# Kernel optimization log

Hardware: AMD Instinct MI355X
Metric: run time of the kernel (lower is better)

Reference implementation:

```python
"""Bidirectional hybrid encoder trunk: DEPTH post-norm (DeepNorm) layers, each with
parallel head groups (2-D neighbourhood attention heads + chunked spatial-gating heads)
sharing one combined input projection and one output projection, followed by a
hierarchical (top-1 group, top-2 expert) mixture of SwiGLU experts.

Inputs : x (BATCH, SEQ, D_MODEL) float32 plus per-layer stacked parameters (leading DEPTH axis).
Output : (BATCH, SEQ, D_MODEL).
"""
import jax, jax.numpy as jnp
from jax import lax
import numpy as np

D_MODEL = 1024
BATCH = 4
SEQ = 4096
DEPTH = 4

GRID_W = 64
NA_HEADS = 8
NA_HEAD_DIM = 64
NA_WIN_ROWS = 8
NA_WIN_COLS = 16
D_NA = NA_HEADS * NA_HEAD_DIM
SGU_GROUPS = 8
SGU_GROUP_DIM = 64
SGU_CHUNK = 128
D_SGU = SGU_GROUPS * SGU_GROUP_DIM
D_MIX = D_NA + D_SGU
D_IN = 3 * D_NA + 2 * D_SGU
MOE_GROUPS = 4
MOE_EXPERTS_PER_GROUP = 4
MOE_EXPERTS = MOE_GROUPS * MOE_EXPERTS_PER_GROUP
MOE_TOP_K = 2
D_EXPERT = 256
DEEPNORM_ALPHA = (2 * DEPTH) ** 0.25
DEEPNORM_BETA = (8 * DEPTH) ** -0.25
LN_EPS = 1e-5


def layer_norm(x, g, b):
    xf = x.astype(jnp.float32)
    mu = jnp.mean(xf, axis=-1, keepdims=True)
    xc = xf - mu
    var = jnp.mean(jnp.square(xc), axis=-1, keepdims=True)
    y = xc * lax.rsqrt(var + LN_EPS) * g.astype(jnp.float32) + b.astype(jnp.float32)
    return y.astype(x.dtype)


def rms_norm(x, g):
    xf = x.astype(jnp.float32)
    y = xf * lax.rsqrt(jnp.mean(jnp.square(xf), axis=-1, keepdims=True) + LN_EPS)
    return (y * g.astype(jnp.float32)).astype(x.dtype)


def neighbourhood_attention(q, k, v, rel_bias):
    """q, k, v: (B, T, H, Dh) (q pre-scaled); rel_bias: (H, 2*NA_WIN_ROWS-1, 2*NA_WIN_COLS-1).
    Each token at grid (r, c) attends to a kh x kw window of grid neighbours, the window
    clamped inside the grid. Keys/values are gathered per query grid row (64 queries)."""
    B, T, H, Dh = q.shape
    rows = T // GRID_W
    kh = min(NA_WIN_ROWS, rows)
    kw = NA_WIN_COLS
    qg = q.reshape(B, rows, GRID_W, H, Dh)
    kg = k.reshape(B, rows, GRID_W, H, Dh)
    vg = v.reshape(B, rows, GRID_W, H, Dh)
    cols = np.arange(GRID_W)
    col_start = np.clip(cols - kw // 2, 0, GRID_W - kw)
    col_idx = col_start[:, None] + np.arange(kw)[None, :]
    dc = jnp.asarray(col_idx - cols[:, None], jnp.int32)
    row_start = np.clip(np.arange(rows) - kh // 2, 0, rows - kh)

    def one_row(args):
        r, rs = args
        q_r = lax.dynamic_index_in_dim(qg, r, axis=1, keepdims=False)
        k_r = lax.dynamic_slice_in_dim(kg, rs, kh, axis=1)
        v_r = lax.dynamic_slice_in_dim(vg, rs, kh, axis=1)
        k_n = k_r[:, :, col_idx]
        v_n = v_r[:, :, col_idx]
        dr = rs + jnp.arange(kh, dtype=jnp.int32) - r
        bias = rel_bias[:, dr[None, :, None] + (NA_WIN_ROWS - 1),
                        dc[:, None, :] + (NA_WIN_COLS - 1)]
        s = jnp.einsum('bchd,bicjhd->bhcij', q_r, k_n)
        logits = s.astype(jnp.float32) + bias.astype(jnp.float32)
        p = jax.nn.softmax(logits.reshape(B, H, GRID_W, kh * kw), axis=-1)
        p = p.reshape(B, H, GRID_W, kh, kw).astype(v.dtype)
        return jnp.einsum('bhcij,bicjhd->bchd', p, v_n)

    out = lax.map(one_row, (jnp.arange(rows, dtype=jnp.int32),
                            jnp.asarray(row_start, jnp.int32)))
    return jnp.transpose(out, (1, 0, 2, 3, 4)).reshape(B, T, H * Dh)


def spatial_gating(u, vs, ln_g, ln_b, w_s, b_s):
    """gMLP spatial gating unit over chunks of SGU_CHUNK positions, one 128x128 position
    mixing matrix per channel group (full matrix: bidirectional).
    u, vs: (B, T, D_SGU); w_s: (G, P, P); b_s: (G, P)."""
    B, T, _ = u.shape
    n_chunks = T // SGU_CHUNK
    vg = vs.reshape(B, T, SGU_GROUPS, SGU_GROUP_DIM)
    vg = layer_norm(vg, ln_g.reshape(SGU_GROUPS, SGU_GROUP_DIM), ln_b.reshape(SGU_GROUPS, SGU_GROUP_DIM))
    vg = vg.reshape(B, n_chunks, SGU_CHUNK, SGU_GROUPS, SGU_GROUP_DIM)
    mixed = jnp.einsum('gpq,bnqgd->bnpgd', w_s, vg) + jnp.transpose(b_s)[:, :, None]
    return u * mixed.reshape(B, T, D_SGU)


def hierarchical_moe(h, w_rg, b_rg, w_re, b_re, w_gate, w_up, w_down):
    """Two-level routing: top-1 expert group (weighted by its softmax probability),
    then top-2 experts within that group (softmax over the two selected logits).
    h: (B, T, D). Experts are SwiGLU MLPs of width D_EXPERT."""
    B, T, D = h.shape
    hf = h.reshape(B * T, D)
    g_logits = (hf @ w_rg).astype(jnp.float32) + b_rg.astype(jnp.float32)
    p_group = jax.nn.softmax(g_logits, axis=-1)
    g_star = jnp.argmax(g_logits, axis=-1)
    gate_group = jnp.take_along_axis(p_group, g_star[:, None], axis=1)
    e_logits = ((hf @ w_re).astype(jnp.float32) + b_re.astype(jnp.float32)
                ).reshape(B * T, MOE_GROUPS, MOE_EXPERTS_PER_GROUP)
    e_sel = jnp.take_along_axis(e_logits, g_star[:, None, None], axis=1)[:, 0]
    top_vals, top_idx = lax.top_k(e_sel, MOE_TOP_K)
    top_w = jax.nn.softmax(top_vals, axis=-1)
    within = jnp.sum(jax.nn.one_hot(top_idx, MOE_EXPERTS_PER_GROUP, dtype=jnp.float32)
                     * top_w[..., None], axis=1)
    combine = (jax.nn.one_hot(g_star, MOE_GROUPS, dtype=jnp.float32)[:, :, None]
               * within[:, None, :] * gate_group[:, :, None]).reshape(B * T, MOE_EXPERTS)
    combine = combine.astype(h.dtype)
    y = jnp.zeros_like(hf)
    for e in range(MOE_EXPERTS):
        act = jax.nn.silu(hf @ w_gate[e]) * (hf @ w_up[e])
        y = y + combine[:, e:e + 1] * (act @ w_down[e])
    return y.reshape(B, T, D)


def setup_inputs(seed: int = 0) -> dict:
    key = jax.random.key(seed)
    ks = jax.random.split(key, 20)
    f32 = jnp.float32
    nrm = lambda k, shape, s: jax.random.normal(k, shape, f32) * s
    x = jax.random.normal(ks[0], (BATCH, SEQ, D_MODEL), f32)
    col_scale = jnp.concatenate([jnp.ones((2 * D_NA,), f32),
                                 jnp.full((D_NA,), DEEPNORM_BETA, f32),
                                 jnp.ones((2 * D_SGU,), f32)])
    w_in = nrm(ks[1], (DEPTH, D_MODEL, D_IN), D_MODEL ** -0.5) * col_scale
    w_out = nrm(ks[2], (DEPTH, D_MIX, D_MODEL), DEEPNORM_BETA * D_MIX ** -0.5)
    na_rel_bias = nrm(ks[3], (DEPTH, NA_HEADS, 2 * NA_WIN_ROWS - 1, 2 * NA_WIN_COLS - 1), 0.02)
    sgu_ln_g = 1.0 + nrm(ks[4], (DEPTH, D_SGU), 0.02)
    sgu_ln_b = nrm(ks[5], (DEPTH, D_SGU), 0.02)
    sgu_w = nrm(ks[6], (DEPTH, SGU_GROUPS, SGU_CHUNK, SGU_CHUNK), SGU_CHUNK ** -0.5)
    sgu_b = 1.0 + nrm(ks[7], (DEPTH, SGU_GROUPS, SGU_CHUNK), 0.02)
    mix_norm_g = 1.0 + nrm(ks[8], (DEPTH, D_MIX), 0.02)
    ln1_g = 1.0 + nrm(ks[9], (DEPTH, D_MODEL), 0.02)
    ln1_b = nrm(ks[10], (DEPTH, D_MODEL), 0.02)
    router_group_w = nrm(ks[11], (DEPTH, D_MODEL, MOE_GROUPS), D_MODEL ** -0.5)
    router_group_b = nrm(ks[12], (DEPTH, MOE_GROUPS), 0.01)
    router_expert_w = nrm(ks[13], (DEPTH, D_MODEL, MOE_EXPERTS), D_MODEL ** -0.5)
    router_expert_b = nrm(ks[14], (DEPTH, MOE_EXPERTS), 0.01)
    expert_w_gate = nrm(ks[15], (DEPTH, MOE_EXPERTS, D_MODEL, D_EXPERT), DEEPNORM_BETA * D_MODEL ** -0.5)
    expert_w_up = nrm(ks[16], (DEPTH, MOE_EXPERTS, D_MODEL, D_EXPERT), DEEPNORM_BETA * D_MODEL ** -0.5)
    expert_w_down = nrm(ks[17], (DEPTH, MOE_EXPERTS, D_EXPERT, D_MODEL), DEEPNORM_BETA * D_EXPERT ** -0.5)
    ln2_g = 1.0 + nrm(ks[18], (DEPTH, D_MODEL), 0.02)
    ln2_b = nrm(ks[19], (DEPTH, D_MODEL), 0.02)
    return {"x": x, "w_in": w_in, "w_out": w_out, "na_rel_bias": na_rel_bias,
            "sgu_ln_g": sgu_ln_g, "sgu_ln_b": sgu_ln_b, "sgu_w": sgu_w, "sgu_b": sgu_b,
            "mix_norm_g": mix_norm_g, "ln1_g": ln1_g, "ln1_b": ln1_b,
            "router_group_w": router_group_w, "router_group_b": router_group_b,
            "router_expert_w": router_expert_w, "router_expert_b": router_expert_b,
            "expert_w_gate": expert_w_gate, "expert_w_up": expert_w_up,
            "expert_w_down": expert_w_down, "ln2_g": ln2_g, "ln2_b": ln2_b}


def reference(x, w_in, w_out, na_rel_bias, sgu_ln_g, sgu_ln_b, sgu_w, sgu_b, mix_norm_g,
              ln1_g, ln1_b, router_group_w, router_group_b, router_expert_w, router_expert_b,
              expert_w_gate, expert_w_up, expert_w_down, ln2_g, ln2_b):
    B, T, _ = x.shape
    splits = [D_NA, 2 * D_NA, 3 * D_NA, 3 * D_NA + D_SGU]
    for l in range(DEPTH):
        proj = jnp.einsum('btd,de->bte', x, w_in[l])
        q, k, v, u, vs = jnp.split(proj, splits, axis=-1)
        q = q.reshape(B, T, NA_HEADS, NA_HEAD_DIM) * (NA_HEAD_DIM ** -0.5)
        k = k.reshape(B, T, NA_HEADS, NA_HEAD_DIM)
        v = v.reshape(B, T, NA_HEADS, NA_HEAD_DIM)
        a_out = neighbourhood_attention(q, k, v, na_rel_bias[l])
        s_out = spatial_gating(jax.nn.gelu(u), jax.nn.gelu(vs), sgu_ln_g[l], sgu_ln_b[l],
                               sgu_w[l], sgu_b[l])
        mixed = jnp.concatenate([rms_norm(a_out, mix_norm_g[l, :D_NA]),
                                 rms_norm(s_out, mix_norm_g[l, D_NA:])], axis=-1)
        mix_out = jnp.einsum('bte,ed->btd', mixed, w_out[l])
        x = layer_norm(DEEPNORM_ALPHA * x + mix_out, ln1_g[l], ln1_b[l])
        moe_out = hierarchical_moe(x, router_group_w[l], router_group_b[l],
                                   router_expert_w[l], router_expert_b[l],
                                   expert_w_gate[l], expert_w_up[l], expert_w_down[l])
        x = layer_norm(DEEPNORM_ALPHA * x + moe_out, ln2_g[l], ln2_b[l])
    return x
```

## Files before the change

### kernel.hip

```cpp
#include <hip/hip_runtime.h>
#include <hip/hip_cooperative_groups.h>
#include <stdint.h>
#include <cstdio>
namespace cg = cooperative_groups;

#ifndef MEGA
#define MEGA 1
#endif
#define DUP_PH 0

typedef unsigned short bf16_t;
typedef short bf16x8 __attribute__((ext_vector_type(8)));
typedef float f32x4 __attribute__((ext_vector_type(4)));
typedef unsigned u32x4 __attribute__((ext_vector_type(4)));
typedef unsigned u32x2 __attribute__((ext_vector_type(2)));

#define NTOK 16384
#define LN_EPS 1e-5f
#define ALPHA 1.681792830507429f
#define NCONV_ITEMS 3985
#define SMEM_BYTES 69632

struct Params {
  const float *x, *w_in, *w_out, *rel_bias, *sgu_ln_g, *sgu_ln_b, *sgu_w, *sgu_b, *mix_g, *ln1_g, *ln1_b,
      *rg_w, *rg_b, *re_w, *re_b, *w_gate, *w_up, *w_down, *ln2_g, *ln2_b;
  float* out;
  bf16_t *Wt_in, *Wt_out, *Wgu, *Wdn, *Wsgu, *xb, *qk, *vT, *ub, *vnT, *mixed, *act, *y, *hb;
  float *x1, *ssq, *wlist;
  bf16_t *Wr_eh, *Wr_el, *Wr_gh, *Wr_gl;
  int *counts, *list, *tokinfo;
  unsigned* bar;
  int never;
  int pad_;
};

__device__ __forceinline__ unsigned cvt_pk_bf16(float lo, float hi) {
  unsigned r; asm("v_cvt_pk_bf16_f32 %0, %1, %2" : "=v"(r) : "v"(lo), "v"(hi)); return r;
}
__device__ __forceinline__ void store_bf16x4(bf16_t* p, float a, float b, float c, float d) {
  u32x2 v; v.x = cvt_pk_bf16(a, b); v.y = cvt_pk_bf16(c, d); *(u32x2*)p = v;
}
__device__ __forceinline__ float gelu_tanh(float x) {
  float z = 0.7978845608028654f * (x + 0.044715f * x * x * x);
  return x / (1.0f + __expf(-2.0f * z));
}
__device__ __forceinline__ int otid() { int t = threadIdx.x; asm volatile("" : "+v"(t)); return t; }
__device__ __forceinline__ float silu(float x) { return x / (1.0f + __expf(-x)); }
template <int CTRL>
__device__ __forceinline__ float dpp_mov(float v) {
  return __builtin_bit_cast(float, __builtin_amdgcn_update_dpp(0, __builtin_bit_cast(int, v), CTRL, 0xf, 0xf, true));
}
__device__ __forceinline__ float row16_sum(float v) {
  v += dpp_mov<0xB1>(v); v += dpp_mov<0x4E>(v); v += dpp_mov<0x141>(v); v += dpp_mov<0x140>(v); return v;
}
__device__ __forceinline__ float wave_sum(float v) {
  v = row16_sum(v); v += __shfl_xor(v, 16); v += __shfl_xor(v, 32); return v;
}

struct NoMid { __device__ __forceinline__ void operator()(f32x4 (&)[4][4]) const {} };
struct MidScale {
  float s[4];
  __device__ __forceinline__ void operator()(f32x4 (&acc)[4][4]) const {
#pragma unroll
    for (int i = 0; i < 4; ++i)
#pragma unroll
      for (int j = 0; j < 4; ++j) acc[i][j] *= s[i];
  }
};

#define GLDS16(gptr, lptr) __builtin_amdgcn_global_load_lds((const unsigned*)(gptr), (__attribute__((address_space(3))) unsigned*)(lptr), 16, 0, 0)

template <class Mid>
__device__ __forceinline__ void gemm_main(unsigned char* smem, const bf16_t* pa0, const bf16_t* pa1, const bf16_t* pa2,
                                          const bf16_t* pa3, const bf16_t* pb0, const bf16_t* pb1, const bf16_t* pb2,
                                          const bf16_t* pb3, int nk, int kmid, bool swapped, f32x4 (&acc)[4][4],
                                          const Mid& mid) {
  const int tid = otid(), lane = tid & 63, wid = tid >> 6, wr = wid >> 1, wc = wid & 1;
  const int srow = tid >> 3;
  const int lch = ((tid & 7) ^ ((srow >> 1) & 7)) * 8 - (tid & 7) * 8;
  pa0 += lch; pa1 += lch; pa2 += lch; pa3 += lch; pb0 += lch; pb1 += lch; pb2 += lch; pb3 += lch;
  const int soff = __builtin_amdgcn_readfirstlane(wid) * 1024;
  const int qi = lane & 15, g = lane >> 4, s = qi >> 1;
  const int aside = swapped ? 16384 : 0, bside = swapped ? 0 : 16384;
  const int offA0 = aside + (wr * 64 + qi) * 128 + (((0 + g) ^ s) << 4);
  const int offA1 = aside + (wr * 64 + qi) * 128 + (((4 + g) ^ s) << 4);
  const int offB0 = bside + (wc * 64 + qi) * 128 + (((0 + g) ^ s) << 4);
  const int offB1 = bside + (wc * 64 + qi) * 128 + (((4 + g) ^ s) << 4);
  {
    unsigned char* d = smem + soff;
    GLDS16(pa0, d); GLDS16(pa1, d + 4096); GLDS16(pa2, d + 8192); GLDS16(pa3, d + 12288);
    GLDS16(pb0, d + 16384); GLDS16(pb1, d + 20480); GLDS16(pb2, d + 24576); GLDS16(pb3, d + 28672);
  }
  asm volatile("s_waitcnt vmcnt(0)" ::: "memory");
  __syncthreads();
  for (int kt = 0; kt < nk; ++kt) {
    unsigned char* buf = smem + ((kt & 1) << 15);
    if (kt + 1 < nk) {
      const int ko = (kt + 1) * 64;
      unsigned char* d = smem + (((kt + 1) & 1) << 15) + soff;
      GLDS16(pa0 + ko, d); GLDS16(pa1 + ko, d + 4096); GLDS16(pa2 + ko, d + 8192); GLDS16(pa3 + ko, d + 12288);
      GLDS16(pb0 + ko, d + 16384); GLDS16(pb1 + ko, d + 20480); GLDS16(pb2 + ko, d + 24576); GLDS16(pb3 + ko, d + 28672);
    }
    if (kt == kmid) mid(acc);
    {
      bf16x8 af0[4], bf0[4], af1[4], bf1[4];
#pragma unroll
      for (int i = 0; i < 4; ++i) af0[i] = *(const bf16x8*)(buf + offA0 + i * 2048);
#pragma unroll
      for (int j = 0; j < 4; ++j) bf0[j] = *(const bf16x8*)(buf + offB0 + j * 2048);
#pragma unroll
      for (int i = 0; i < 4; ++i) af1[i] = *(const bf16x8*)(buf + offA1 + i * 2048);
#pragma unroll
      for (int j = 0; j < 4; ++j) bf1[j] = *(const bf16x8*)(buf + offB1 + j * 2048);
      asm volatile("s_waitcnt lgkmcnt(8)" ::: "memory");
      __builtin_amdgcn_s_setprio(1);
#pragma unroll
      for (int i = 0; i < 4; ++i)
#pragma unroll
        for (int j = 0; j < 4; ++j) acc[i][j] = __builtin_amdgcn_mfma_f32_16x16x32_bf16(bf0[j], af0[i], acc[i][j], 0, 0, 0);
      asm volatile("s_waitcnt lgkmcnt(0)" ::: "memory");
#pragma unroll
      for (int i = 0; i < 4; ++i)
#pragma unroll
        for (int j = 0; j < 4; ++j) acc[i][j] = __builtin_amdgcn_mfma_f32_16x16x32_bf16(bf1[j], af1[i], acc[i][j], 0, 0, 0);
      __builtin_amdgcn_s_setprio(0);
    }
    asm volatile("s_waitcnt vmcnt(0)" ::: "memory");
    __syncthreads();
  }
}

#define ZERO_ACC(acc)                                   \
  _Pragma("unroll") for (int i_ = 0; i_ < 4; ++i_)      \
  _Pragma("unroll") for (int j_ = 0; j_ < 4; ++j_) acc[i_][j_] = (f32x4){0.f, 0.f, 0.f, 0.f};

__device__ void conv_x(const Params& p, int bid, int nblk) {
  const size_t n8 = (size_t)NTOK * 1024 / 8;
  for (size_t i = (size_t)bid * 256 + threadIdx.x; i < n8; i += (size_t)nblk * 256) {
    const float4 a = *(const float4*)(p.x + i * 8), b = *(const float4*)(p.x + i * 8 + 4);
    u32x4 v; v.x = cvt_pk_bf16(a.x, a.y); v.y = cvt_pk_bf16(a.z, a.w); v.z = cvt_pk_bf16(b.x, b.y); v.w = cvt_pk_bf16(b.z, b.w);
    *(u32x4*)(p.xb + i * 8) = v;
  }
}

__device__ void tconv_tile(float* tile, const float* src, int src_ld, const float* kscale, bf16_t* dst, int dst_ld, int rstep) {
  const int t = otid();
#pragma unroll
  for (int i = 0; i < 4; ++i) {
    const int k = (t >> 4) + 16 * i, n4 = (t & 15) * 4;
    float4 v = *(const float4*)(src + (size_t)k * src_ld + n4);
    if (kscale) { const float sc = kscale[k]; v.x *= sc; v.y *= sc; v.z *= sc; v.w *= sc; }
    float* d = tile + k * 65 + n4;
    d[0] = v.x; d[1] = v.y; d[2] = v.z; d[3] = v.w;
  }
  __syncthreads();
  {
    const int n = t >> 2, kc = (t & 3) * 16;
    float f[16];
#pragma unroll
    for (int q = 0; q < 16; ++q) f[q] = tile[(kc + q) * 65 + n];
    u32x4 v0, v1;
    v0.x = cvt_pk_bf16(f[0], f[1]); v0.y = cvt_pk_bf16(f[2], f[3]); v0.z = cvt_pk_bf16(f[4], f[5]); v0.w = cvt_pk_bf16(f[6], f[7]);
    v1.x = cvt_pk_bf16(f[8], f[9]); v1.y = cvt_pk_bf16(f[10], f[11]); v1.z = cvt_pk_bf16(f[12], f[13]); v1.w = cvt_pk_bf16(f[14], f[15]);
    bf16_t* o = dst + (size_t)((n >> 4) * rstep + (n & 15)) * dst_ld + kc;
    *(u32x4*)o = v0; *(u32x4*)(o + 8) = v1;
  }
  __syncthreads();
}

__device__ void conv_item(const Params& p, int l, int it, unsigned char* smem) {
  float* tile = (float*)smem;
  if (it < 640) {
    const int kt = it / 40, ntile = it % 40;
    tconv_tile(tile, p.w_in + (size_t)l * 1024 * 2560 + (size_t)kt * 64 * 2560 + ntile * 64, 2560, nullptr,
               p.Wt_in + (size_t)ntile * 64 * 1024 + kt * 64, 1024, 16);
  } else if (it < 896) {
    const int r = it - 640, kt = r / 16, ntile = r % 16;
    tconv_tile(tile, p.w_out + (size_t)l * 1024 * 1024 + (size_t)kt * 64 * 1024 + ntile * 64, 1024, p.mix_g + l * 1024 + kt * 64,
               p.Wt_out + (size_t)ntile * 64 * 1024 + kt * 64, 1024, 16);
  } else if (it < 2944) {
    const int r0 = it - 896, e = r0 >> 7, r = r0 & 127, which = r >> 6, r2 = r & 63, kt = r2 >> 2, ntile = r2 & 3;
    const float* src = (which ? p.w_up : p.w_gate) + (size_t)(l * 16 + e) * 1024 * 256 + (size_t)kt * 64 * 256 + ntile * 64;
    tconv_tile(tile, src, 256, nullptr, p.Wgu + (size_t)e * 512 * 1024 + (size_t)(ntile * 128 + which * 16) * 1024 + kt * 64, 1024, 32);
  } else if (it < 3968) {
    const int r0 = it - 2944, e = r0 >> 6, r = r0 & 63, kt = r >> 4, ntile = r & 15;
    tconv_tile(tile, p.w_down + (size_t)(l * 16 + e) * 256 * 1024 + (size_t)kt * 64 * 1024 + ntile * 64, 1024, nullptr,
               p.Wdn + (size_t)e * 1024 * 256 + (size_t)ntile * 64 * 256 + kt * 64, 256, 16);
  } else if (it == 3984) {
    for (int i = threadIdx.x; i < 16384; i += 256) {
      const int jj = i & 7, j = (i >> 3) & 15, g = (i >> 7) & 3, kb = i >> 9;
      const int k = 32 * kb + 8 * g + jj;
      const float we = p.re_w[(size_t)(l * 1024 + k) * 16 + j];
      const float wg = (j < 4) ? p.rg_w[(size_t)(l * 1024 + k) * 4 + j] : 0.0f;
      const unsigned eh = cvt_pk_bf16(we, 0.f) & 0xffffu, gh = cvt_pk_bf16(wg, 0.f) & 0xffffu;
      const unsigned el = cvt_pk_bf16(we - __uint_as_float(eh << 16), 0.f) & 0xffffu;
      const unsigned gl = cvt_pk_bf16(wg - __uint_as_float(gh << 16), 0.f) & 0xffffu;
      p.Wr_eh[i] = (bf16_t)eh; p.Wr_el[i] = (bf16_t)el; p.Wr_gh[i] = (bf16_t)gh; p.Wr_gl[i] = (bf16_t)gl;
    }
  } else {
    const int j = it - 3968;
    const float* src = p.sgu_w + (size_t)l * 131072 + (size_t)j * 8192 + threadIdx.x * 32;
    bf16_t* dst = p.Wsgu + (size_t)j * 8192 + threadIdx.x * 32;
#pragma unroll
    for (int q = 0; q < 4; ++q) {
      const float4 a = *(const float4*)(src + q * 8), b = *(const float4*)(src + q * 8 + 4);
      u32x4 v; v.x = cvt_pk_bf16(a.x, a.y); v.y = cvt_pk_bf16(a.z, a.w); v.z = cvt_pk_bf16(b.x, b.y); v.w = cvt_pk_bf16(b.z, b.w);
      *(u32x4*)(dst + q * 8) = v;
    }
  }
}

__device__ void p1_tile(const Params& p, int l, int t, unsigned char* smem) {
  const int x_ = t & 7, j_ = t >> 3, rd_ = j_ >> 6, lb_ = j_ & 63;
  const int mt = (rd_ < 4) ? (x_ * 16 + (rd_ & 1) * 8 + (lb_ & 7)) : (x_ * 16 + (lb_ & 15));
  const int nt = (rd_ < 4) ? ((rd_ >> 1) * 8 + (lb_ >> 3)) : (16 + (lb_ >> 4));
  const int type = nt >> 2;
  const bool swapped = (type == 2) || (type == 4);
  const int tid = otid(), lane = tid & 63, wid = tid >> 6, wr = wid >> 1, wc = wid & 1;
  const int srow = tid >> 3, sch = tid & 7, qi = lane & 15, g = lane >> 4;
  const bf16_t* A = p.xb + (size_t)(mt * 128 + srow) * 1024 + sch * 8;
  const bf16_t* B = p.Wt_in + (size_t)(nt * 128 + srow) * 1024 + sch * 8;
  f32x4 acc[4][4];
  ZERO_ACC(acc);
  gemm_main(smem, A, A + 32 * 1024, A + 64 * 1024, A + 96 * 1024, B, B + 32 * 1024, B + 64 * 1024, B + 96 * 1024, 16, -1, swapped, acc, NoMid());
  if (!swapped) {
#pragma unroll
    for (int i = 0; i < 4; ++i) {
      const int m = mt * 128 + wr * 64 + i * 16 + qi;
#pragma unroll
      for (int j = 0; j < 4; ++j) {
        const int n = nt * 128 + wc * 64 + j * 16 + 4 * g;
        f32x4 v = acc[i][j];
        if (type == 0) v *= 0.125f;
        if (type == 3) { v[0] = gelu_tanh(v[0]); v[1] = gelu_tanh(v[1]); v[2] = gelu_tanh(v[2]); v[3] = gelu_tanh(v[3]); }
        bf16_t* dst = (type == 3) ? (p.ub + (size_t)m * 512 + (n - 1536)) : (p.qk + (size_t)m * 1024 + n);
        store_bf16x4(dst, v[0], v[1], v[2], v[3]);
      }
    }
  } else {
    const int bidx = (mt * 128) >> 12, tokbase = (mt * 128) & 4095;
    bf16_t* dstb = (type == 2) ? p.vT : p.vnT;
    const int fbase = (type == 2) ? 1024 : 2048;
    if (type == 4) {
#pragma unroll
      for (int i = 0; i < 4; ++i)
#pragma unroll
        for (int j = 0; j < 4; ++j)
#pragma unroll
          for (int r = 0; r < 4; ++r) acc[i][j][r] = gelu_tanh(acc[i][j][r]);
      float gam[4], bet[4];
#pragma unroll
      for (int i = 0; i < 4; ++i) {
        const int f = nt * 128 + wr * 64 + i * 16 + qi - 2048;
        gam[i] = p.sgu_ln_g[l * 512 + f]; bet[i] = p.sgu_ln_b[l * 512 + f];
      }
#pragma unroll
      for (int j = 0; j < 4; ++j)
#pragma unroll
        for (int r = 0; r < 4; ++r) {
          float s1 = acc[0][j][r] + acc[1][j][r] + acc[2][j][r] + acc[3][j][r];
          s1 = row16_sum(s1);
          const float mu = s1 * (1.0f / 64.0f);
          float s2 = 0.f;
#pragma unroll
          for (int i = 0; i < 4; ++i) { const float d = acc[i][j][r] - mu; s2 += d * d; }
          s2 = row16_sum(s2);
          const float rstd = rsqrtf(s2 * (1.0f / 64.0f) + LN_EPS);
#pragma unroll
          for (int i = 0; i < 4; ++i) acc[i][j][r] = (acc[i][j][r] - mu) * rstd * gam[i] + bet[i];
        }
    }
#pragma unroll
    for (int i = 0; i < 4; ++i) {
      const int f = nt * 128 + wr * 64 + i * 16 + qi - fbase;
#pragma unroll
      for (int j = 0; j < 4; ++j) {
        const int tok = tokbase + wc * 64 + j * 16 + 4 * g;
        store_bf16x4(dstb + ((size_t)(bidx * 512 + f)) * 4096 + tok, acc[i][j][0], acc[i][j][1], acc[i][j][2], acc[i][j][3]);
      }
    }
  }
}

__device__ void attn_phase(const Params& p, int l, int bid, int nblk, unsigned char* smem) {
  const int tid = otid(), lane = tid & 63, w = tid >> 6, qi = lane & 15, g = lane >> 4;
  unsigned char* Kb = smem;
  unsigned char* Vb = smem + 32768;
  float* sbias = (float*)(smem + 32768 + 33792);
  const int c0 = (w == 0) ? 0 : (w == 1) ? 8 : (w == 2) ? 24 : 32;
  const int cq = 16 * w + qi, cs = min(max(cq - 8, 0), 48);
  const int krow = tid >> 3, kch = tid & 7;
  const int ksoff = krow * 128 + ((kch ^ ((krow >> 1) & 7)) << 4);
  const int vd = tid >> 5, vc = tid & 31;
  const int vsoff = vd * 528 + vc * 16;
  u32x4 st[8], st2[8];
#define ATT_ISSUE_K(it_)                                                                                              \
  do {                                                                                                                \
    const int h_ = (it_) & 7, br_ = (it_) >> 3, r_ = br_ & 63, b_ = br_ >> 6, rs_ = min(max(r_ - 4, 0), 56);          \
    const bf16_t* kg_ = p.qk + ((size_t)b_ * 4096 + rs_ * 64 + krow) * 1024 + 512 + h_ * 64 + kch * 8;                \
    _Pragma("unroll") for (int i = 0; i < 8; ++i) st[i] = *(const u32x4*)(kg_ + (size_t)(32 * i) * 1024);            \
    _Pragma("unroll") for (int i = 0; i < 8; ++i) st2[i] = *(const u32x4*)(kg_ + (size_t)(256 + 32 * i) * 1024);     \
  } while (0)
  int it = bid;
  if (it < 2048) ATT_ISSUE_K(it);
  while (it < 2048) {
    const int h = it & 7, br = it >> 3, r = br & 63, b = br >> 6;
    const int rs = min(max(r - 4, 0), 56);
    const size_t tokq = (size_t)b * 4096 + r * 64 + cq;
    const bf16_t* vg = p.vT + ((size_t)(b * 512 + h * 64 + vd)) * 4096 + rs * 64 + vc * 8;
    const float rb0 = p.rel_bias[(size_t)(l * 8 + h) * 465 + tid];
    const float rb1 = p.rel_bias[(size_t)(l * 8 + h) * 465 + min(tid + 256, 464)];
    bf16x8 qf0 = *(const bf16x8*)(p.qk + tokq * 1024 + h * 64 + g * 8);
    bf16x8 qf1 = *(const bf16x8*)(p.qk + tokq * 1024 + h * 64 + 32 + g * 8);
    __syncthreads();
    sbias[tid] = rb0;
    if (tid + 256 < 465) sbias[tid + 256] = rb1;
#pragma unroll
    for (int i = 0; i < 8; ++i) *(u32x4*)(Kb + ksoff + i * 4096) = st[i];
#pragma unroll
    for (int i = 0; i < 8; ++i) st[i] = *(const u32x4*)(vg + (size_t)(8 * i) * 4096);
    __syncthreads();
    f32x4 s[8][2];
#pragma unroll
    for (int jh = 0; jh < 2; ++jh) {
#pragma unroll
      for (int jj = 0; jj < 4; ++jj)
#pragma unroll
        for (int ch = 0; ch < 2; ++ch) {
          const int kl = jj * 64 + c0 + 16 * ch + qi;
          const int sw = (kl >> 1) & 7;
          const bf16x8 kf0 = *(const bf16x8*)(Kb + kl * 128 + (((0 + g) ^ sw) << 4));
          const bf16x8 kf1 = *(const bf16x8*)(Kb + kl * 128 + (((4 + g) ^ sw) << 4));
          f32x4 a = {0.f, 0.f, 0.f, 0.f};
          a = __builtin_amdgcn_mfma_f32_16x16x32_bf16(kf0, qf0, a, 0, 0, 0);
          a = __builtin_amdgcn_mfma_f32_16x16x32_bf16(kf1, qf1, a, 0, 0, 0);
          s[jh * 4 + jj][ch] = a;
        }
      if (jh == 0) {
        __syncthreads();
#pragma unroll
        for (int i = 0; i < 8; ++i) *(u32x4*)(Kb + ksoff + i * 4096) = st2[i];
#pragma unroll
        for (int i = 0; i < 8; ++i) st2[i] = *(const u32x4*)(vg + (size_t)(8 * i) * 4096 + 256);
        __syncthreads();
      }
    }
#pragma unroll
    for (int i = 0; i < 8; ++i) *(u32x4*)(Vb + vsoff + i * 8 * 528) = st[i];
    float mx = -1e30f;
#pragma unroll
    for (int j = 0; j < 8; ++j)
#pragma unroll
      for (int ch = 0; ch < 2; ++ch)
#pragma unroll
        for (int rg = 0; rg < 4; ++rg) {
          const int kc = c0 + 16 * ch + 4 * g + rg;
          const bool valid = (kc >= cs) && (kc < cs + 16);
          const int bidx = valid ? ((rs + j - r + 7) * 31 + (kc - cq) + 15) : 0;
          const float v = valid ? (s[j][ch][rg] + sbias[bidx]) : -1e30f;
          s[j][ch][rg] = v;
          mx = fmaxf(mx, v);
        }
    mx = fmaxf(mx, __shfl_xor(mx, 16)); mx = fmaxf(mx, __shfl_xor(mx, 32));
// ... 254 lines not shown
#pragma unroll
  for (int k = 1; k < 4; ++k) { const bool bb = gl[k] > gmax; gmax = bb ? gl[k] : gmax; gs = bb ? k : gs; }
  float psum = 0.f;
#pragma unroll
  for (int k = 0; k < 4; ++k) psum += __expf(gl[k] - gmax);
  const float gate = 1.0f / psum;
  float es[4];
#pragma unroll
  for (int k = 0; k < 4; ++k) es[k] = De[k] + p.re_b[l * 16 + 4 * g + k];
  int i0 = 0; float v0 = es[0];
#pragma unroll
  for (int k = 1; k < 4; ++k) { const bool bb = es[k] > v0; v0 = bb ? es[k] : v0; i0 = bb ? k : i0; }
  int i1 = 0; float v1 = -3.0e38f;
#pragma unroll
  for (int k = 0; k < 4; ++k) { const bool bb = (k != i0) && (es[k] > v1); v1 = bb ? es[k] : v1; i1 = bb ? k : i1; }
  const float ex = __expf(v1 - v0);
  const float tw0 = 1.0f / (1.0f + ex), tw1 = ex / (1.0f + ex);
  const bool commit = (g == gs) && (j < 8);
  const int e0 = gs * 4 + i0, e1 = gs * 4 + i1;
  int lp0 = 0, lp1 = 0;
  if (commit) { lp0 = atomicAdd(&scnt[e0], 1); lp1 = atomicAdd(&scnt[e1], 1); }
  __syncthreads();
  if (tid < 16) sbase[tid] = atomicAdd(p.counts + l * 16 + tid, scnt[tid]);
  __syncthreads();
  if (commit) {
    const int pos0 = sbase[e0] + lp0, pos1 = sbase[e1] + lp1;
    p.list[e0 * NTOK + pos0] = tok; p.wlist[e0 * NTOK + pos0] = gate * tw0;
    p.list[e1 * NTOK + pos1] = tok; p.wlist[e1 * NTOK + pos1] = gate * tw1;
    int4 ti; ti.x = e0; ti.y = pos0; ti.z = e1; ti.w = pos1;
    *(int4*)(p.tokinfo + (size_t)tok * 4) = ti;
  }
}

__device__ __forceinline__ int moe_total_mtiles(const int* cnts) {
  int tot = 0;
#pragma unroll
  for (int e = 0; e < 16; ++e) tot += (cnts[e] + 127) >> 7;
  return tot;
}
__device__ __forceinline__ void moe_find(const int* cnts, int mi, int& e_out, int& ml, int& off, int& cnt) {
  int rem = mi, o = 0; e_out = 0; ml = 0; off = 0; cnt = 1;
  bool found = false;
#pragma unroll
  for (int e = 0; e < 16; ++e) {
    const int c = cnts[e], mtl = (c + 127) >> 7;
    if (!found && rem < mtl) { found = true; e_out = e; ml = rem; off = o; cnt = c; }
    rem -= mtl; o += c;
  }
}

__device__ void p5_tile(const Params& p, int l, int t, int mtot, unsigned char* smem) {
  const int mi = (t >> 5) * 8 + (t & 7), nt = (t >> 3) & 3;
  if (mi >= mtot) return;
  int e, ml, off, cnt;
  moe_find(p.counts + l * 16, mi, e, ml, off, cnt);
  const int tid = otid(), lane = tid & 63, wid = tid >> 6, wr = wid >> 1, wc = wid & 1;
  const int srow = tid >> 3, sch = tid & 7, qi = lane & 15, g = lane >> 4;
  const bf16_t* pa[4];
#pragma unroll
  for (int i = 0; i < 4; ++i) {
    const int ridx = min(ml * 128 + srow + 32 * i, cnt - 1);
    const int tok = p.list[e * NTOK + ridx];
    pa[i] = p.xb + (size_t)tok * 1024 + sch * 8;
  }
  const bf16_t* B = p.Wgu + ((size_t)e * 512 + nt * 128 + srow) * 1024 + sch * 8;
  f32x4 acc[4][4];
  ZERO_ACC(acc);
  gemm_main(smem, pa[0], pa[1], pa[2], pa[3], B, B + 32 * 1024, B + 64 * 1024, B + 96 * 1024, 16, -1, false, acc, NoMid());
#pragma unroll
  for (int i = 0; i < 4; ++i) {
    const int rloc = ml * 128 + wr * 64 + i * 16 + qi;
    if (rloc < cnt) {
      const size_t slot = (size_t)off + rloc;
#pragma unroll
      for (int jp = 0; jp < 2; ++jp) {
        const f32x4 ga = acc[i][2 * jp], up = acc[i][2 * jp + 1];
        const int col = 64 * nt + 32 * wc + 16 * jp + 4 * g;
        store_bf16x4(p.act + slot * 256 + col, silu(ga[0]) * up[0], silu(ga[1]) * up[1], silu(ga[2]) * up[2], silu(ga[3]) * up[3]);
      }
    }
  }
}

__device__ void p6_tile(const Params& p, int l, int t, int mtot, unsigned char* smem) {
  const int mi = (t >> 6) * 8 + (t & 7), nt = (t >> 3) & 7;
  if (mi >= mtot) return;
  int e, ml, off, cnt;
  moe_find(p.counts + l * 16, mi, e, ml, off, cnt);
  const int tid = otid(), lane = tid & 63, wid = tid >> 6, wr = wid >> 1, wc = wid & 1;
  const int srow = tid >> 3, sch = tid & 7, qi = lane & 15, g = lane >> 4;
  const bf16_t* pa[4];
#pragma unroll
  for (int i = 0; i < 4; ++i) {
    const int ridx = min(ml * 128 + srow + 32 * i, cnt - 1);
    pa[i] = p.act + ((size_t)off + ridx) * 256 + sch * 8;
  }
  const bf16_t* B = p.Wdn + ((size_t)e * 1024 + nt * 128 + srow) * 256 + sch * 8;
  f32x4 acc[4][4];
  ZERO_ACC(acc);
  gemm_main(smem, pa[0], pa[1], pa[2], pa[3], B, B + 32 * 256, B + 64 * 256, B + 96 * 256, 4, -1, false, acc, NoMid());
#pragma unroll
  for (int i = 0; i < 4; ++i) {
    const int rloc = ml * 128 + wr * 64 + i * 16 + qi;
    if (rloc < cnt) {
      const float wgt = p.wlist[e * NTOK + rloc];
      const size_t slot = (size_t)off + rloc;
#pragma unroll
      for (int j = 0; j < 4; ++j) {
        const int n = nt * 128 + wc * 64 + j * 16 + 4 * g;
        store_bf16x4(p.y + slot * 1024 + n, acc[i][j][0] * wgt, acc[i][j][1] * wgt, acc[i][j][2] * wgt, acc[i][j][3] * wgt);
      }
    }
  }
}

template <int NT>
__device__ __forceinline__ void p7_tokens(const Params& p, int l, int tok0, int tstride) {
  const int lane = otid() & 63;
  int4 ti[NT];
#pragma unroll
  for (int u = 0; u < NT; ++u) ti[u] = *(const int4*)(p.tokinfo + (size_t)(tok0 + u * tstride) * 4);
  int off0[NT], off1[NT];
#pragma unroll
  for (int u = 0; u < NT; ++u) { off0[u] = 0; off1[u] = 0; }
#pragma unroll
  for (int e = 0; e < 16; ++e) {
    const int c = p.counts[l * 16 + e];
#pragma unroll
    for (int u = 0; u < NT; ++u) { if (e < ti[u].x) off0[u] += c; if (e < ti[u].z) off1[u] += c; }
  }
  float4 xr[NT][4]; u32x2 ya[NT][4], yb[NT][4];
#pragma unroll
  for (int u = 0; u < NT; ++u) {
    const int tok = tok0 + u * tstride;
    const size_t s0 = (size_t)off0[u] + ti[u].y, s1 = (size_t)off1[u] + ti[u].w;
#pragma unroll
    for (int q = 0; q < 4; ++q) {
      const int c = q * 256 + lane * 4;
      xr[u][q] = *(const float4*)(p.x1 + (size_t)tok * 1024 + c);
      ya[u][q] = *(const u32x2*)(p.y + s0 * 1024 + c);
      yb[u][q] = *(const u32x2*)(p.y + s1 * 1024 + c);
    }
  }
  float4 gg[4], bb[4];
#pragma unroll
  for (int q = 0; q < 4; ++q) {
    gg[q] = *(const float4*)(p.ln2_g + l * 1024 + q * 256 + lane * 4);
    bb[q] = *(const float4*)(p.ln2_b + l * 1024 + q * 256 + lane * 4);
  }
#pragma unroll
  for (int u = 0; u < NT; ++u) {
    const int tok = tok0 + u * tstride;
    float hv[16];
#pragma unroll
    for (int q = 0; q < 4; ++q) {
      hv[q * 4 + 0] = ALPHA * xr[u][q].x + (__uint_as_float(ya[u][q].x << 16) + __uint_as_float(yb[u][q].x << 16));
      hv[q * 4 + 1] = ALPHA * xr[u][q].y + (__uint_as_float(ya[u][q].x & 0xffff0000u) + __uint_as_float(yb[u][q].x & 0xffff0000u));
      hv[q * 4 + 2] = ALPHA * xr[u][q].z + (__uint_as_float(ya[u][q].y << 16) + __uint_as_float(yb[u][q].y << 16));
      hv[q * 4 + 3] = ALPHA * xr[u][q].w + (__uint_as_float(ya[u][q].y & 0xffff0000u) + __uint_as_float(yb[u][q].y & 0xffff0000u));
    }
    float s1s = 0.f;
#pragma unroll
    for (int c = 0; c < 16; ++c) s1s += hv[c];
    const float mu = wave_sum(s1s) * (1.0f / 1024.0f);
    float s2 = 0.f;
#pragma unroll
    for (int c = 0; c < 16; ++c) { const float d = hv[c] - mu; s2 += d * d; }
    const float rstd = rsqrtf(wave_sum(s2) * (1.0f / 1024.0f) + LN_EPS);
#pragma unroll
    for (int q = 0; q < 4; ++q) {
      const int c = q * 256 + lane * 4;
      float4 o;
      o.x = (hv[q * 4 + 0] - mu) * rstd * gg[q].x + bb[q].x; o.y = (hv[q * 4 + 1] - mu) * rstd * gg[q].y + bb[q].y;
      o.z = (hv[q * 4 + 2] - mu) * rstd * gg[q].z + bb[q].z; o.w = (hv[q * 4 + 3] - mu) * rstd * gg[q].w + bb[q].w;
      if (l == 3) *(float4*)(p.out + (size_t)tok * 1024 + c) = o;
      else store_bf16x4(p.xb + (size_t)tok * 1024 + c, o.x, o.y, o.z, o.w);
    }
  }
}

#define XB_TMO      128
#define XB_XCNT(j)  (256  + 64 * (j))
#define XB_XSUB(j)  (1280 + 64 * (j))
#define XB_XGEN(j)  (2304 + 64 * (j))
#define XB_TOP      3328
#define XB_TOPGEN   3392
#define XCD_BAR_WORDS 3456
#define XB_SPIN_CAP (1u << 22)
__device__ __forceinline__ unsigned xb_ld(unsigned* p) { return __hip_atomic_load(p, __ATOMIC_RELAXED, __HIP_MEMORY_SCOPE_AGENT); }
__device__ __forceinline__ unsigned xb_add(unsigned* p, unsigned v) { return __hip_atomic_fetch_add(p, v, __ATOMIC_RELAXED, __HIP_MEMORY_SCOPE_AGENT); }
__device__ __forceinline__ unsigned xb_xcc_id() { return (unsigned)__builtin_amdgcn_s_getreg((3 << 11) | 20) & 0xFu; }
#define XB_SPIN(cond, bar) do { unsigned _sp = 0; while (cond) { __builtin_amdgcn_s_sleep(1); \
    if ((++_sp & 255u) == 0u) { if (xb_ld(&(bar)[XB_TMO])) break; if (_sp > XB_SPIN_CAP) { atomicAdd(&(bar)[XB_TMO], 1u); break; } } } } while (0)
struct XcdBarrier { unsigned* bar; unsigned x; volatile unsigned* st; };
__device__ __forceinline__ XcdBarrier xcd_barrier_post(unsigned* bar, volatile unsigned* st) {
  XcdBarrier b; b.bar = bar; b.x = xb_xcc_id(); b.st = st;
  if (threadIdx.x == 0) (void)xb_add(&bar[XB_XCNT(b.x)], 1u);
  return b;
}
__device__ __forceinline__ void xcd_barrier_complete(unsigned* bar, unsigned x, unsigned& nloc, unsigned& nx) {
  const unsigned G = gridDim.x;
  unsigned sum, cnt, mine, sp = 0u;
  for (;;) {
    sum = 0u; cnt = 0u; mine = 0u;
#pragma unroll
    for (unsigned j = 0; j < 16; ++j) { const unsigned c = xb_ld(&bar[XB_XCNT(j)]); sum += c; cnt += (c > 0u) ? 1u : 0u; mine = (j == x) ? c : mine; }
    if (sum == G) break;
    __builtin_amdgcn_s_sleep(1);
    if ((++sp & 255u) == 0u) { if (xb_ld(&bar[XB_TMO])) break; if (sp > XB_SPIN_CAP) { atomicAdd(&bar[XB_TMO], 1u); break; } }
  }
  nloc = mine > 0u ? mine : 1u; nx = cnt > 0u ? cnt : 1u;
}
__device__ __forceinline__ void xcd_barrier(const XcdBarrier& b) {
  asm volatile("s_waitcnt vmcnt(0)" ::: "memory");
  __syncthreads();
  if (threadIdx.x == 0) {
    unsigned* bar = b.bar;
    __builtin_amdgcn_s_waitcnt(0);
    unsigned nloc = b.st[0], nx = b.st[1];
    if (nloc == 0u) { xcd_barrier_complete(bar, b.x, nloc, nx); b.st[0] = nloc; b.st[1] = nx; }
    const unsigned old = xb_add(&bar[XB_XSUB(b.x)], 1u);
    const unsigned gen = old / nloc;
    if (old + 1u == (gen + 1u) * nloc) {
      __builtin_amdgcn_fence(__ATOMIC_RELEASE, "agent");
      asm volatile("s_waitcnt vmcnt(0)" ::: "memory");
      const unsigned og = xb_add(&bar[XB_TOP], 1u);
      const unsigned tg = og / nx;
      if (og + 1u == (tg + 1u) * nx) xb_add(&bar[XB_TOPGEN], 1u);
      else XB_SPIN(xb_ld(&bar[XB_TOPGEN]) == tg, bar);
      __builtin_amdgcn_fence(__ATOMIC_ACQUIRE, "agent");
      xb_add(&bar[XB_XGEN(b.x)], 1u);
      asm volatile("s_waitcnt vmcnt(0)" ::: "memory");
    } else {
      XB_SPIN(xb_ld(&bar[XB_XGEN(b.x)]) == gen, bar);
      __builtin_amdgcn_fence(__ATOMIC_ACQUIRE, "agent");
      asm volatile("s_waitcnt vmcnt(0)" ::: "memory");
    }
  }
  __syncthreads();
}

__device__ __forceinline__ void run_phase(const Params& p, int ph, int l, int bid, int nblk, unsigned char* smem, float* sbias) {
  switch (ph) {
    case 0: {
      if (bid == 0 && threadIdx.x < 64) p.counts[threadIdx.x] = 0;
      conv_x(p, bid, nblk);
      for (int it = bid; it < NCONV_ITEMS; it += nblk) conv_item(p, 0, it, smem);
    } break;
    case 1: for (int t = bid; t < 2560; t += nblk) p1_tile(p, l, t, smem); break;
    case 2:
      attn_phase(p, l, bid, nblk, smem);
      for (int it = bid; it < 1024; it += nblk) sgu_item(p, l, it, smem);
      break;
    case 3: for (int t = bid; t < 1024; t += nblk) p3_tile(p, l, t, smem); break;
    case 4: for (int it = bid; it < NTOK / 32; it += nblk) p4_batch(p, l, it, smem); break;
    case 5: { const int mtot = moe_total_mtiles(p.counts + l * 16), nt = ((mtot + 7) >> 3) * 32; for (int t = bid; t < nt; t += nblk) p5_tile(p, l, t, mtot, smem); } break;
    case 6: { const int mtot = moe_total_mtiles(p.counts + l * 16), nt = ((mtot + 7) >> 3) * 64; for (int t = bid; t < nt; t += nblk) p6_tile(p, l, t, mtot, smem); } break;
    case 7: {
      { const int nw = nblk * 4; int tok = bid * 4 + (threadIdx.x >> 6);
        for (; tok + 3 * nw < NTOK; tok += 4 * nw) p7_tokens<4>(p, l, tok, nw);
        for (; tok < NTOK; tok += nw) p7_tokens<1>(p, l, tok, nw); }
      if (l < 3) for (int it = bid; it < NCONV_ITEMS; it += nblk) conv_item(p, l + 1, it, smem);
    } break;
  }
}

template <int PH>
__global__ void __launch_bounds__(256, 2) phase_kernel(Params p, int l) {
  __shared__ __attribute__((aligned(16))) unsigned char smem[SMEM_BYTES];
  run_phase(p, PH, l, blockIdx.x, gridDim.x, smem, (float*)smem);
}

#if MEGA
__global__ void __launch_bounds__(256, 2) mega_kernel(Params p) {
  __shared__ __attribute__((aligned(16))) unsigned char smem[SMEM_BYTES];
  __shared__ uint4 xb_words;
  float* sbias = (float*)smem;
  cg::grid_group grid = cg::this_grid();
  const int bid = blockIdx.x, nblk = gridDim.x;
  if (threadIdx.x == 0) xb_words = make_uint4(0u, 0u, 0u, 0u);
  __syncthreads();
  XcdBarrier xb = xcd_barrier_post(p.bar, (volatile unsigned*)&xb_words);
  run_phase(p, 0, 0, bid, nblk, smem, sbias);
  if (p.never) grid.sync();
  xcd_barrier(xb);
#pragma unroll 1
  for (int l = 0; l < 4; ++l) {
#pragma unroll 1
    for (int ph = 1; ph <= 7; ++ph) {
      run_phase(p, ph, l, bid, nblk, smem, sbias);
#if DUP_PH
      if (ph == DUP_PH) { xcd_barrier(xb); run_phase(p, ph, l, bid, nblk, smem, sbias); }
#endif
      if (!(l == 3 && ph == 7)) xcd_barrier(xb);
    }
  }
}
#endif

extern "C" void kernel_launch(void* const* d_in, const int* in_sizes, int n_in, void* d_out, int out_size, void* d_ws,
                              size_t ws_size, hipStream_t stream) {
  Params p{};
  p.x = (const float*)d_in[0]; p.w_in = (const float*)d_in[1]; p.w_out = (const float*)d_in[2]; p.rel_bias = (const float*)d_in[3];
  p.sgu_ln_g = (const float*)d_in[4]; p.sgu_ln_b = (const float*)d_in[5]; p.sgu_w = (const float*)d_in[6]; p.sgu_b = (const float*)d_in[7];
  p.mix_g = (const float*)d_in[8]; p.ln1_g = (const float*)d_in[9]; p.ln1_b = (const float*)d_in[10];
  p.rg_w = (const float*)d_in[11]; p.rg_b = (const float*)d_in[12]; p.re_w = (const float*)d_in[13]; p.re_b = (const float*)d_in[14];
  p.w_gate = (const float*)d_in[15]; p.w_up = (const float*)d_in[16]; p.w_down = (const float*)d_in[17];
  p.ln2_g = (const float*)d_in[18]; p.ln2_b = (const float*)d_in[19];
  p.out = (float*)d_out;
  unsigned char* w = (unsigned char*)d_ws;
  size_t o = 0;
  auto take = [&](size_t bytes) { unsigned char* r = w + o; o += (bytes + 255) & ~(size_t)255; return r; };
  p.Wt_in = (bf16_t*)take((size_t)2560 * 1024 * 2);
  p.Wt_out = (bf16_t*)take((size_t)1024 * 1024 * 2);
  p.Wgu = (bf16_t*)take((size_t)16 * 512 * 1024 * 2);
  p.Wdn = (bf16_t*)take((size_t)16 * 1024 * 256 * 2);
  p.Wsgu = (bf16_t*)take((size_t)8 * 128 * 128 * 2);
  p.xb = (bf16_t*)take((size_t)NTOK * 1024 * 2);
  p.x1 = (float*)take((size_t)NTOK * 1024 * 4);
  unsigned char* r1 = take((size_t)NTOK * 2560 * 2);
  p.qk = (bf16_t*)r1;
  p.vT = (bf16_t*)(r1 + (size_t)NTOK * 1024 * 2);
  p.ub = (bf16_t*)(r1 + (size_t)NTOK * 1536 * 2);
  p.vnT = (bf16_t*)(r1 + (size_t)NTOK * 2048 * 2);
  p.y = (bf16_t*)r1;
  p.hb = (bf16_t*)r1;
  unsigned char* r2 = take((size_t)NTOK * 1024 * 2);
  p.mixed = (bf16_t*)r2;
  p.act = (bf16_t*)r2;
  p.ssq = (float*)take((size_t)NTOK * 16 * 4);
  p.wlist = (float*)take((size_t)16 * NTOK * 4);
  p.list = (int*)take((size_t)16 * NTOK * 4);
  p.tokinfo = (int*)take((size_t)NTOK * 4 * 4);
  p.counts = (int*)take(256);
  p.Wr_eh = (bf16_t*)take(16384 * 2); p.Wr_el = (bf16_t*)take(16384 * 2);
  p.Wr_gh = (bf16_t*)take(16384 * 2); p.Wr_gl = (bf16_t*)take(16384 * 2);
  p.bar = (unsigned*)take(XCD_BAR_WORDS * 4);
#if MEGA
  static int grid_blocks = 0;
  if (!grid_blocks) {
// ... 26 lines not shown
```

Measured before the change: 2.061 ms.

## Prefetch next tile's first K-slab during epilogue in input-projection and MoE down GEMMs

Splits the GEMM prologue into a separate issue step so the first async global-to-LDS load for the next persistent tile is issued before the current tile's epilogue runs. This applies to the input-projection phase and the MoE down-projection phase. The goal is to hide per-tile load latency behind epilogue stores. The risk is an LDS race, because the next tile's first slab goes into buffer 0 while it may still be read. There is also added register pressure from carrying the next tile's pointers.

```diff
diff --git a/kernel.hip b/kernel.hip
--- a/kernel.hip
+++ b/kernel.hip
@@ -70,7 +70,17 @@
 
 #define GLDS16(gptr, lptr) __builtin_amdgcn_global_load_lds((const unsigned*)(gptr), (__attribute__((address_space(3))) unsigned*)(lptr), 16, 0, 0)
 
-template <class Mid>
+__device__ __forceinline__ void gemm_issue0(unsigned char* smem, const bf16_t* pa0, const bf16_t* pa1, const bf16_t* pa2,
+                                            const bf16_t* pa3, const bf16_t* pb0, const bf16_t* pb1, const bf16_t* pb2,
+                                            const bf16_t* pb3) {
+  const int tid = otid(), wid = tid >> 6, srow = tid >> 3;
+  const int lch = ((tid & 7) ^ ((srow >> 1) & 7)) * 8 - (tid & 7) * 8;
+  unsigned char* d = smem + __builtin_amdgcn_readfirstlane(wid) * 1024;
+  GLDS16(pa0 + lch, d); GLDS16(pa1 + lch, d + 4096); GLDS16(pa2 + lch, d + 8192); GLDS16(pa3 + lch, d + 12288);
+  GLDS16(pb0 + lch, d + 16384); GLDS16(pb1 + lch, d + 20480); GLDS16(pb2 + lch, d + 24576); GLDS16(pb3 + lch, d + 28672);
+}
+
+template <bool PRE = false, class Mid>
 __device__ __forceinline__ void gemm_main(unsigned char* smem, const bf16_t* pa0, const bf16_t* pa1, const bf16_t* pa2,
                                           const bf16_t* pa3, const bf16_t* pb0, const bf16_t* pb1, const bf16_t* pb2,
                                           const bf16_t* pb3, int nk, int kmid, bool swapped, f32x4 (&acc)[4][4],
@@ -86,7 +96,7 @@
   const int offA1 = aside + (wr * 64 + qi) * 128 + (((4 + g) ^ s) << 4);
   const int offB0 = bside + (wc * 64 + qi) * 128 + (((0 + g) ^ s) << 4);
   const int offB1 = bside + (wc * 64 + qi) * 128 + (((4 + g) ^ s) << 4);
-  {
+  if (!PRE) {
     unsigned char* d = smem + soff;
     GLDS16(pa0, d); GLDS16(pa1, d + 4096); GLDS16(pa2, d + 8192); GLDS16(pa3, d + 12288);
     GLDS16(pb0, d + 16384); GLDS16(pb1, d + 20480); GLDS16(pb2, d + 24576); GLDS16(pb3, d + 28672);
@@ -210,19 +220,16 @@
   }
 }
 
-__device__ void p1_tile(const Params& p, int l, int t, unsigned char* smem) {
+__device__ __forceinline__ void p1_decode(int t, int& mt, int& nt) {
   const int x_ = t & 7, j_ = t >> 3, rd_ = j_ >> 6, lb_ = j_ & 63;
-  const int mt = (rd_ < 4) ? (x_ * 16 + (rd_ & 1) * 8 + (lb_ & 7)) : (x_ * 16 + (lb_ & 15));
-  const int nt = (rd_ < 4) ? ((rd_ >> 1) * 8 + (lb_ >> 3)) : (16 + (lb_ >> 4));
+  mt = (rd_ < 4) ? (x_ * 16 + (rd_ & 1) * 8 + (lb_ & 7)) : (x_ * 16 + (lb_ & 15));
+  nt = (rd_ < 4) ? ((rd_ >> 1) * 8 + (lb_ >> 3)) : (16 + (lb_ >> 4));
+}
+__device__ __forceinline__ void p1_epilogue(const Params& p, int l, int mt, int nt, f32x4 (&acc)[4][4]) {
   const int type = nt >> 2;
   const bool swapped = (type == 2) || (type == 4);
   const int tid = otid(), lane = tid & 63, wid = tid >> 6, wr = wid >> 1, wc = wid & 1;
-  const int srow = tid >> 3, sch = tid & 7, qi = lane & 15, g = lane >> 4;
-  const bf16_t* A = p.xb + (size_t)(mt * 128 + srow) * 1024 + sch * 8;
-  const bf16_t* B = p.Wt_in + (size_t)(nt * 128 + srow) * 1024 + sch * 8;
-  f32x4 acc[4][4];
-  ZERO_ACC(acc);
-  gemm_main(smem, A, A + 32 * 1024, A + 64 * 1024, A + 96 * 1024, B, B + 32 * 1024, B + 64 * 1024, B + 96 * 1024, 16, -1, swapped, acc, NoMid());
+  const int qi = lane & 15, g = lane >> 4;
   if (!swapped) {
 #pragma unroll
     for (int i = 0; i < 4; ++i) {
@@ -279,6 +286,38 @@
         store_bf16x4(dstb + ((size_t)(bidx * 512 + f)) * 4096 + tok, acc[i][j][0], acc[i][j][1], acc[i][j][2], acc[i][j][3]);
       }
     }
+  }
+}
+
+
+__device__ void p1_phase(const Params& p, int l, int bid, int nblk, unsigned char* smem) {
+  const int tid0 = otid();
+  int t = bid, mt = 0, nt = 0;
+  const bf16_t* A = nullptr; const bf16_t* B = nullptr;
+  if (t < 2560) {
+    p1_decode(t, mt, nt);
+    A = p.xb + (size_t)(mt * 128 + (tid0 >> 3)) * 1024 + (tid0 & 7) * 8;
+    B = p.Wt_in + (size_t)(nt * 128 + (tid0 >> 3)) * 1024 + (tid0 & 7) * 8;
+    __syncthreads();
+    gemm_issue0(smem, A, A + 32 * 1024, A + 64 * 1024, A + 96 * 1024, B, B + 32 * 1024, B + 64 * 1024, B + 96 * 1024);
+  }
+  while (t < 2560) {
+    const int type = nt >> 2;
+    const bool swapped = (type == 2) || (type == 4);
+    f32x4 acc[4][4];
+    ZERO_ACC(acc);
+    gemm_main<true>(smem, A, A + 32 * 1024, A + 64 * 1024, A + 96 * 1024, B, B + 32 * 1024, B + 64 * 1024, B + 96 * 1024, 16, -1, swapped, acc, NoMid());
+    const int tn = t + nblk;
+    int mtn = mt, ntn = nt;
+    if (tn < 2560) {
+      p1_decode(tn, mtn, ntn);
+      const int tid = otid();
+      A = p.xb + (size_t)(mtn * 128 + (tid >> 3)) * 1024 + (tid & 7) * 8;
+      B = p.Wt_in + (size_t)(ntn * 128 + (tid >> 3)) * 1024 + (tid & 7) * 8;
+      gemm_issue0(smem, A, A + 32 * 1024, A + 64 * 1024, A + 96 * 1024, B, B + 32 * 1024, B + 64 * 1024, B + 96 * 1024);
+    }
+    p1_epilogue(p, l, mt, nt, acc);
+    mt = mtn; nt = ntn; t = tn;
   }
 }
 
@@ -699,35 +738,59 @@
   }
 }
 
-__device__ void p6_tile(const Params& p, int l, int t, int mtot, unsigned char* smem) {
-  const int mi = (t >> 6) * 8 + (t & 7), nt = (t >> 3) & 7;
-  if (mi >= mtot) return;
-  int e, ml, off, cnt;
-  moe_find(p.counts + l * 16, mi, e, ml, off, cnt);
-  const int tid = otid(), lane = tid & 63, wid = tid >> 6, wr = wid >> 1, wc = wid & 1;
-  const int srow = tid >> 3, sch = tid & 7, qi = lane & 15, g = lane >> 4;
-  const bf16_t* pa[4];
-#pragma unroll
-  for (int i = 0; i < 4; ++i) {
-    const int ridx = min(ml * 128 + srow + 32 * i, cnt - 1);
-    pa[i] = p.act + ((size_t)off + ridx) * 256 + sch * 8;
-  }
-  const bf16_t* B = p.Wdn + ((size_t)e * 1024 + nt * 128 + srow) * 256 + sch * 8;
-  f32x4 acc[4][4];
-  ZERO_ACC(acc);
-  gemm_main(smem, pa[0], pa[1], pa[2], pa[3], B, B + 32 * 256, B + 64 * 256, B + 96 * 256, 4, -1, false, acc, NoMid());
-#pragma unroll
-  for (int i = 0; i < 4; ++i) {
-    const int rloc = ml * 128 + wr * 64 + i * 16 + qi;
-    if (rloc < cnt) {
-      const float wgt = p.wlist[e * NTOK + rloc];
-      const size_t slot = (size_t)off + rloc;
-#pragma unroll
-      for (int j = 0; j < 4; ++j) {
-        const int n = nt * 128 + wc * 64 + j * 16 + 4 * g;
-        store_bf16x4(p.y + slot * 1024 + n, acc[i][j][0] * wgt, acc[i][j][1] * wgt, acc[i][j][2] * wgt, acc[i][j][3] * wgt);
+struct P6Tile { int e, ml, off, cnt, nt; const bf16_t* pa0; const bf16_t* pa1; const bf16_t* pa2; const bf16_t* pa3; const bf16_t* B; };
+__device__ __forceinline__ int p6_next(int t, int ntot, int mtot, int nblk) {
+  while (t < ntot && ((t >> 6) * 8 + (t & 7)) >= mtot) t += nblk;
+  return t;
+}
+__device__ __forceinline__ void p6_setup(const Params& p, int l, int t, P6Tile& T) {
+  const int mi = (t >> 6) * 8 + (t & 7);
+  T.nt = (t >> 3) & 7;
+  moe_find(p.counts + l * 16, mi, T.e, T.ml, T.off, T.cnt);
+  const int tid = otid(), srow = tid >> 3, sch = tid & 7;
+  const bf16_t* base = p.act + (size_t)T.off * 256 + sch * 8;
+  T.pa0 = base + (size_t)min(T.ml * 128 + srow, T.cnt - 1) * 256;
+  T.pa1 = base + (size_t)min(T.ml * 128 + srow + 32, T.cnt - 1) * 256;
+  T.pa2 = base + (size_t)min(T.ml * 128 + srow + 64, T.cnt - 1) * 256;
+  T.pa3 = base + (size_t)min(T.ml * 128 + srow + 96, T.cnt - 1) * 256;
+  T.B = p.Wdn + ((size_t)T.e * 1024 + T.nt * 128 + srow) * 256 + sch * 8;
+}
+__device__ void p6_phase(const Params& p, int l, int bid, int nblk, unsigned char* smem) {
+  const int mtot = moe_total_mtiles(p.counts + l * 16), ntot = ((mtot + 7) >> 3) * 64;
+  P6Tile cur, nxt;
+  int t = p6_next(bid, ntot, mtot, nblk);
+  if (t < ntot) {
+    p6_setup(p, l, t, cur);
+    __syncthreads();
+    gemm_issue0(smem, cur.pa0, cur.pa1, cur.pa2, cur.pa3, cur.B, cur.B + 32 * 256, cur.B + 64 * 256, cur.B + 96 * 256);
+  }
+  while (t < ntot) {
+    f32x4 acc[4][4];
+    ZERO_ACC(acc);
+    gemm_main<true>(smem, cur.pa0, cur.pa1, cur.pa2, cur.pa3, cur.B, cur.B + 32 * 256, cur.B + 64 * 256, cur.B + 96 * 256, 4, -1, false, acc, NoMid());
+    const int tn = p6_next(t + nblk, ntot, mtot, nblk);
+    nxt = cur;
+    if (tn < ntot) {
+      p6_setup(p, l, tn, nxt);
+      gemm_issue0(smem, nxt.pa0, nxt.pa1, nxt.pa2, nxt.pa3, nxt.B, nxt.B + 32 * 256, nxt.B + 64 * 256, nxt.B + 96 * 256);
+    }
+    {
+      const int tid = otid(), lane = tid & 63, wid = tid >> 6, wr = wid >> 1, wc = wid & 1, qi = lane & 15, g = lane >> 4;
+#pragma unroll
+      for (int i = 0; i < 4; ++i) {
+        const int rloc = cur.ml * 128 + wr * 64 + i * 16 + qi;
+        if (rloc < cur.cnt) {
+          const float wgt = p.wlist[cur.e * NTOK + rloc];
+          const size_t slot = (size_t)cur.off + rloc;
+#pragma unroll
+          for (int j = 0; j < 4; ++j) {
+            const int n = cur.nt * 128 + wc * 64 + j * 16 + 4 * g;
+            store_bf16x4(p.y + slot * 1024 + n, acc[i][j][0] * wgt, acc[i][j][1] * wgt, acc[i][j][2] * wgt, acc[i][j][3] * wgt);
+          }
+        }
       }
     }
+    cur = nxt; t = tn;
   }
 }
 
@@ -864,7 +927,7 @@
       conv_x(p, bid, nblk);
       for (int it = bid; it < NCONV_ITEMS; it += nblk) conv_item(p, 0, it, smem);
     } break;
-    case 1: for (int t = bid; t < 2560; t += nblk) p1_tile(p, l, t, smem); break;
+    case 1: p1_phase(p, l, bid, nblk, smem); break;
     case 2:
       attn_phase(p, l, bid, nblk, smem);
       for (int it = bid; it < 1024; it += nblk) sgu_item(p, l, it, smem);
@@ -872,7 +935,7 @@
     case 3: for (int t = bid; t < 1024; t += nblk) p3_tile(p, l, t, smem); break;
     case 4: for (int it = bid; it < NTOK / 32; it += nblk) p4_batch(p, l, it, smem); break;
     case 5: { const int mtot = moe_total_mtiles(p.counts + l * 16), nt = ((mtot + 7) >> 3) * 32; for (int t = bid; t < nt; t += nblk) p5_tile(p, l, t, mtot, smem); } break;
-    case 6: { const int mtot = moe_total_mtiles(p.counts + l * 16), nt = ((mtot + 7) >> 3) * 64; for (int t = bid; t < nt; t += nblk) p6_tile(p, l, t, mtot, smem); } break;
+    case 6: p6_phase(p, l, bid, nblk, smem); break;
     case 7: {
       { const int nw = nblk * 4; int tok = bid * 4 + (threadIdx.x >> 6);
         for (; tok + 3 * nw < NTOK; tok += 4 * nw) p7_tokens<4>(p, l, tok, nw);
```

Measured after the change: 2.054 ms. About the same (-0.3%).
